# Optimization experiments

Measured on AMD Instinct MI355X. Metric: run time of the kernel, lower is better.

Reference implementation:

```python
import math
import jax, jax.numpy as jnp
from jax import lax

D_MODEL = 1024
BATCH = 2
SEQ = 16384
DEPTH = 2
DEC_BATCH = 8
DEC_SEQ = 16
PAST_LEN = 1024

CHUNK = 64
N_EVEN = (DEPTH + 1) // 2
N_ODD = DEPTH // 2
N_HEADS = 8
KV_HEADS = 2
HEAD_DIM = 64
GROUP = N_HEADS // KV_HEADS
WINDOW = 128
BAND_PREV = WINDOW // CHUNK
ATTN_WIDTH = N_HEADS * HEAD_DIM
KV_WIDTH = KV_HEADS * HEAD_DIM
NUM_BUCKETS = 32
MAX_DISTANCE = 128
POOL_WINDOWS = (2, 4, 8, 16)
POOL_GROUPS = 4
POOL_WIDTH = D_MODEL // 2
POOL_GW = POOL_WIDTH // POOL_GROUPS
POOL_HIST = max(POOL_WINDOWS) - 1
EVEN_IN = ATTN_WIDTH + 2 * KV_WIDTH + POOL_WIDTH
MIX_WIDTH = ATTN_WIDTH + POOL_WIDTH
CONV_WIDTH = 3
CONV_HIST = CONV_WIDTH - 1
D_FF = 4 * D_MODEL
EPS = 1e-6
NEG_INF = -1e30


def rms_norm(x, g):
    xf = x.astype(jnp.float32)
    y = xf * lax.rsqrt(jnp.mean(xf * xf, axis=-1, keepdims=True) + EPS)
    return (y * g.astype(jnp.float32)).astype(x.dtype)


def rel_bucket(rel):
    half = NUM_BUCKETS // 2
    max_exact = half // 2
    n = jnp.abs(rel)
    large = max_exact + (jnp.log(jnp.maximum(n, 1).astype(jnp.float32) / max_exact)
                         / math.log(MAX_DISTANCE / max_exact) * (half - max_exact)).astype(jnp.int32)
    large = jnp.minimum(large, half - 1)
    return jnp.where(rel > 0, half, 0) + jnp.where(n < max_exact, n, large)


def head_bias(rel_bias, rel):
    b = rel_bias[rel_bucket(rel)].astype(jnp.float32)
    q_len, k_len = rel.shape
    return jnp.transpose(b, (2, 0, 1)).reshape(KV_HEADS, GROUP, q_len, k_len)


def sink_softmax(logits, sinks):
    s = sinks.reshape(KV_HEADS, GROUP)[:, :, None, None].astype(jnp.float32)
    m = jnp.maximum(jnp.max(logits, axis=-1, keepdims=True), s)
    e = jnp.exp(logits - m)
    return e / (jnp.sum(e, axis=-1, keepdims=True) + jnp.exp(s - m))


def banded_attention_prompt(q, k, v, sinks, rel_bias):
    B, S = q.shape[:2]
    nc = S // CHUNK
    band = (BAND_PREV + 1) * CHUNK
    qb = q.reshape(B, nc, CHUNK, KV_HEADS, GROUP, HEAD_DIM)
    pad = ((0, 0), (BAND_PREV * CHUNK, 0), (0, 0), (0, 0))
    kc = jnp.pad(k, pad).reshape(B, nc + BAND_PREV, CHUNK, KV_HEADS, HEAD_DIM)
    vc = jnp.pad(v, pad).reshape(B, nc + BAND_PREV, CHUNK, KV_HEADS, HEAD_DIM)
    kb = jnp.concatenate([kc[:, j:j + nc] for j in range(BAND_PREV + 1)], axis=2)
    vb = jnp.concatenate([vc[:, j:j + nc] for j in range(BAND_PREV + 1)], axis=2)
    logits = jnp.einsum('bnqhgd,bnkhd->bnhgqk', qb, kb).astype(jnp.float32) * (HEAD_DIM ** -0.5)
    rel = jnp.arange(band)[None, :] - BAND_PREV * CHUNK - jnp.arange(CHUNK)[:, None]
    bias = head_bias(rel_bias, rel)
    valid = (jnp.arange(nc)[:, None] - BAND_PREV + jnp.arange(band)[None, :] // CHUNK) >= 0
    logits = jnp.where(valid[None, :, None, None, None, :], logits + bias, NEG_INF)
    p = sink_softmax(logits, sinks)
    out = jnp.einsum('bnhgqk,bnkhd->bnqhgd', p.astype(v.dtype), vb)
    return out.reshape(B, S, ATTN_WIDTH)


def window_attention_sample(q, k, v, cache_k, cache_v, sinks, rel_bias):
    B, L = q.shape[:2]
    wc = cache_k.shape[1]
    k_all = jnp.concatenate([cache_k, k], axis=1)
    v_all = jnp.concatenate([cache_v, v], axis=1)
    qh = q.reshape(B, L, KV_HEADS, GROUP, HEAD_DIM)
    logits = jnp.einsum('bqhgd,bkhd->bhgqk', qh, k_all).astype(jnp.float32) * (HEAD_DIM ** -0.5)
    qpos = PAST_LEN + jnp.arange(L)
    kpos = PAST_LEN - wc + jnp.arange(wc + L)
    p = sink_softmax(logits + head_bias(rel_bias, kpos[None, :] - qpos[:, None]), sinks)
    out = jnp.einsum('bhgqk,bkhd->bqhgd', p.astype(v.dtype), v_all)
    return out.reshape(B, L, ATTN_WIDTH), k_all[:, -wc:], v_all[:, -wc:]


def multiscale_pool(u_prev, u, pos0, w_map, scale):
    B, L = u.shape[:2]
    ext = jnp.concatenate([u_prev, u], axis=1)
    cs = jnp.cumsum(ext.astype(jnp.float32), axis=1)
    cs = jnp.pad(cs, ((0, 0), (1, 0), (0, 0)))
    pos = (pos0 + jnp.arange(L)).astype(jnp.float32)[None, :, None]
    uf = u.astype(jnp.float32)
    diffs = []
    for g, w in enumerate(POOL_WINDOWS):
        sl = slice(g * POOL_GW, (g + 1) * POOL_GW)
        s = cs[:, POOL_HIST + 1:, sl] - cs[:, POOL_HIST + 1 - w:POOL_HIST + 1 - w + L, sl]
        cnt = jnp.minimum(pos + 1.0, float(w))
        diffs.append(s / cnt - uf[..., sl])
    d = jnp.stack(diffs, axis=2).astype(u.dtype)
    y = jnp.einsum('blgc,gcd->blgd', d, w_map).reshape(B, L, POOL_WIDTH) * scale
    return y, ext[:, -POOL_HIST:]


def short_conv_mixer(xn, conv_prev, w_in, w_conv, w_out):
    L = xn.shape[1]
    b, c, h = jnp.split(xn @ w_in, 3, axis=-1)
    ext = jnp.concatenate([conv_prev, c * h], axis=1)
    y = sum(w_conv[j] * ext[:, j:j + L] for j in range(CONV_WIDTH))
    return (b * y) @ w_out, ext[:, -CONV_HIST:]


def sq_relu_mlp(xn, w1, w2):
    return jnp.square(jax.nn.relu(xn @ w1)) @ w2


def trunk(x, cache_k, cache_v, st_pool, st_conv, win, pos0, weights):
    (norm_mix, norm_ffn, ffn_w1, ffn_w2, ev_w_in, ev_w_out, q_norm, k_norm, attn_sinks,
     rel_bias, pool_w, pool_scale, conv_w_in, conv_w, conv_w_out) = weights
    prompt = cache_k is None
    B, L = x.shape[:2]
    nk, nv, npool, nconv = [], [], [], []
    for l in range(DEPTH):
        i = l // 2
        xn = rms_norm(x, norm_mix[l])
        if l % 2 == 0:
            q, k, v, u = jnp.split(xn @ ev_w_in[i], [ATTN_WIDTH, ATTN_WIDTH + KV_WIDTH, ATTN_WIDTH + 2 * KV_WIDTH], axis=-1)
            q = rms_norm(q.reshape(B, L, N_HEADS, HEAD_DIM), q_norm[i])
            k = rms_norm(k.reshape(B, L, KV_HEADS, HEAD_DIM), k_norm[i])
            v = v.reshape(B, L, KV_HEADS, HEAD_DIM)
            if prompt:
                a = banded_attention_prompt(q, k, v, attn_sinks[i], rel_bias)
                k_new, v_new = k[:, -win:], v[:, -win:]
                u_prev = jnp.zeros((B, POOL_HIST, POOL_WIDTH), u.dtype)
            else:
                a, k_new, v_new = window_attention_sample(q, k, v, cache_k[i], cache_v[i], attn_sinks[i], rel_bias)
                u_prev = st_pool[i]
            p, pool_new = multiscale_pool(u_prev, u, pos0, pool_w[i], pool_scale[i])
            y = jnp.concatenate([a, p], axis=-1) @ ev_w_out[i]
            nk.append(k_new); nv.append(v_new); npool.append(pool_new)
        else:
            conv_prev = jnp.zeros((B, CONV_HIST, D_MODEL), x.dtype) if prompt else st_conv[i]
            y, conv_new = short_conv_mixer(xn, conv_prev, conv_w_in[i], conv_w[i], conv_w_out[i])
            nconv.append(conv_new)
        x = x + y
        x = x + sq_relu_mlp(rms_norm(x, norm_ffn[l]), ffn_w1[l], ffn_w2[l])
    return x, jnp.stack(nk), jnp.stack(nv), jnp.stack(npool), jnp.stack(nconv)


def setup_inputs(seed: int = 0) -> dict:
    key = jax.random.key(seed)
    ks = jax.random.split(key, 24)
    f32 = jnp.float32
    nrm = lambda k, shape, s: jax.random.normal(k, shape, f32) * s
    win = min(WINDOW, PAST_LEN)
    return {
        'x_prompt': nrm(ks[0], (BATCH, SEQ, D_MODEL), 1.0),
        'x_sample': nrm(ks[1], (DEC_BATCH, DEC_SEQ, D_MODEL), 1.0),
        'cache_k': nrm(ks[2], (N_EVEN, DEC_BATCH, win, KV_HEADS, HEAD_DIM), 1.0),
        'cache_v': nrm(ks[3], (N_EVEN, DEC_BATCH, win, KV_HEADS, HEAD_DIM), 1.0),
        'state_pool': nrm(ks[4], (N_EVEN, DEC_BATCH, POOL_HIST, POOL_WIDTH), 1.0),
        'state_conv': nrm(ks[5], (N_ODD, DEC_BATCH, CONV_HIST, D_MODEL), 1.0),
        'norm_mix': 1.0 + nrm(ks[6], (DEPTH, D_MODEL), 0.05),
        'norm_ffn': 1.0 + nrm(ks[7], (DEPTH, D_MODEL), 0.05),
        'ffn_w1': nrm(ks[8], (DEPTH, D_MODEL, D_FF), D_MODEL ** -0.5),
        'ffn_w2': nrm(ks[9], (DEPTH, D_FF, D_MODEL), D_FF ** -0.5),
        'ev_w_in': nrm(ks[10], (N_EVEN, D_MODEL, EVEN_IN), D_MODEL ** -0.5),
        'ev_w_out': nrm(ks[11], (N_EVEN, MIX_WIDTH, D_MODEL), MIX_WIDTH ** -0.5),
        'q_norm': 1.0 + nrm(ks[12], (N_EVEN, HEAD_DIM), 0.05),
        'k_norm': 1.0 + nrm(ks[13], (N_EVEN, HEAD_DIM), 0.05),
        'attn_sinks': nrm(ks[14], (N_EVEN, N_HEADS), 0.5),
        'rel_bias': nrm(ks[15], (NUM_BUCKETS, N_HEADS), 0.5),
        'pool_w': nrm(ks[16], (N_EVEN, POOL_GROUPS, POOL_GW, POOL_GW), POOL_GW ** -0.5),
        'pool_scale': 1.0 + nrm(ks[17], (N_EVEN, POOL_WIDTH), 0.1),
        'conv_w_in': nrm(ks[18], (N_ODD, D_MODEL, 3 * D_MODEL), D_MODEL ** -0.5),
        'conv_w': nrm(ks[19], (N_ODD, CONV_WIDTH, D_MODEL), 0.5),
        'conv_w_out': nrm(ks[20], (N_ODD, D_MODEL, D_MODEL), D_MODEL ** -0.5),
    }


def reference(x_prompt, x_sample, cache_k, cache_v, state_pool, state_conv, norm_mix, norm_ffn, ffn_w1, ffn_w2,
              ev_w_in, ev_w_out, q_norm, k_norm, attn_sinks, rel_bias, pool_w, pool_scale, conv_w_in, conv_w, conv_w_out):
    weights = (norm_mix, norm_ffn, ffn_w1, ffn_w2, ev_w_in, ev_w_out, q_norm, k_norm, attn_sinks,
               rel_bias, pool_w, pool_scale, conv_w_in, conv_w, conv_w_out)
    win = cache_k.shape[2]
    y_prompt, k_p, v_p, pool_p, conv_p = trunk(x_prompt, None, None, None, None, win, 0, weights)
    y_sample, k_s, v_s, pool_s, conv_s = trunk(x_sample, cache_k, cache_v, state_pool, state_conv, win, PAST_LEN, weights)
    return (y_prompt, y_sample, k_p, v_p, pool_p, conv_p, k_s, v_s, pool_s, conv_s)
```

## Files before the change

kernel.hip:

```cpp
#include <hip/hip_runtime.h>
#include <cstdio>
#include <cstdint>

#define LAS __attribute__((address_space(3)))
#define GAS __attribute__((address_space(1)))
typedef unsigned short bf16;
typedef short bf16x8 __attribute__((ext_vector_type(8)));
typedef short s16x4 __attribute__((ext_vector_type(4)));
typedef float f32x2 __attribute__((ext_vector_type(2)));
typedef float f32x4 __attribute__((ext_vector_type(4)));
typedef float f32x16 __attribute__((ext_vector_type(16)));
typedef unsigned u32x2 __attribute__((ext_vector_type(2)));
typedef unsigned u32x4 __attribute__((ext_vector_type(4)));
typedef __bf16 bf16x2_t __attribute__((ext_vector_type(2)));

#ifndef MK_N_LAUNCHES
#define MK_N_LAUNCHES 1
#endif
constexpr int NPH = 11;
constexpr int N_LAUNCHES = MK_N_LAUNCHES;
static_assert(N_LAUNCHES == 1 || N_LAUNCHES == NPH, "MK_N_LAUNCHES is 1 or 11");

constexpr int DM = 1024, SEQ = 16384, NBATCH = 2, MPR = NBATCH * SEQ, MSR = 128, MT = MPR + MSR, NTILE = 128;
constexpr int EVIN = 1280, DFF = 4096, CIN = 3072;
// ... 10 lines not shown
constexpr size_t WS_W2 = WS_W1 + 8 * MiB;
constexpr size_t WS_WCIN = WS_W2 + 8 * MiB;
constexpr size_t WS_WCOUT = WS_WCIN + 6 * MiB;
constexpr size_t WS_S0 = 32 * MiB;
constexpr size_t WS_S1 = WS_S0 + 65 * MiB;
constexpr size_t WS_QKVU = WS_S1 + 65 * MiB;
constexpr size_t WS_H = WS_QKVU + 81 * MiB;
constexpr size_t WS_W2B = WS_H + 257 * MiB;
constexpr size_t WS_END = WS_W2B + 8 * MiB;
static_assert(WS_WCOUT + 2 * MiB <= WS_S0 && (size_t)MT * 2048 <= 65 * MiB && (size_t)MT * 2560 <= 81 * MiB && (size_t)MT * 8192 <= 257 * MiB && WS_END <= 512 * MiB, "ws map");
static_assert(WS_SS + (size_t)MT * 64 + 128 * 32 * 4 <= WS_POOLW, "ws map ss (+ the sample rows' 32-slot table behind it)");
constexpr int CW_BAR = 4096;

__device__ __forceinline__ unsigned pk2(float lo, float hi) { f32x2 v = {lo, hi}; bf16x2_t b = __builtin_convertvector(v, bf16x2_t); return __builtin_bit_cast(unsigned, b); }
__device__ __forceinline__ u32x4 pk8(f32x4 a, f32x4 b) { u32x4 w; w.x = pk2(a[0], a[1]); w.y = pk2(a[2], a[3]); w.z = pk2(b[0], b[1]); w.w = pk2(b[2], b[3]); return w; }
__device__ __forceinline__ float bf_lo(unsigned w) { return __uint_as_float(w << 16); }
__device__ __forceinline__ float bf_hi(unsigned w) { return __uint_as_float(w & 0xffff0000u); }
__device__ __forceinline__ float sq4(f32x4 v) { return (v[0] * v[0] + v[1] * v[1]) + (v[2] * v[2] + v[3] * v[3]); }
__device__ __forceinline__ float wave_sum(float v) {
#pragma unroll
    for (int o = 1; o < 64; o <<= 1) v += __shfl_xor(v, o);
    return v;
}
__device__ __forceinline__ size_t qk_off(size_t r, int c) { return (r >> 8) * (size_t)(256 * 1280) + (size_t)(c >> 5) * 8192 + (r & 255) * 32 + (c & 31); }
__device__ __forceinline__ size_t be_off(size_t r, int c) { return (r >> 8) * (size_t)(256 * 2048) + (size_t)(c >> 5) * 8192 + (r & 255) * 32 + (c & 31); }
#define LDS_WAIT() asm volatile("s_waitcnt lgkmcnt(0)" ::: "memory")
#define VM_WAIT() asm volatile("s_waitcnt vmcnt(0)" ::: "memory")

namespace pg8 {
constexpr int RVT_UNITS_ = 12;
constexpr int BM = 256, BK = 64, HALF = 128, HTB = HALF * BK * 2, STAGE_BYTES = 8 * HTB, NXCD = 8, WGM = 8;
__host__ __device__ __forceinline__ int lds_byte(int r, int c) { const int st = (r >> 4) * 2 + (c >> 5), rr = r & 15, cc = c & 31, ob = rr * 64 + cc * 2; return st * 1024 + (ob ^ (((ob >> 9) & 1) << 5)); }
__host__ __device__ __forceinline__ void stage_rc(int b, int& R, int& C) { const int st = b / 1024, sb = b % 1024, swz = sb ^ (((sb >> 9) & 1) << 5); R = (st >> 1) * 16 + swz / 64; C = (st & 1) * 32 + (swz % 64) / 2; }
__host__ __device__ __forceinline__ int perm32(int rho) { const int n = rho >> 4, i = rho & 15; return 8 * (i >> 2) + 4 * n + (i & 3); }
struct Unit { int pm, pn, idx; };
struct StaticOrder {
    int nM, nN, nwg, G, c;
    __device__ void init(int nM_, int nN_, int G_, int c_) { nM = nM_; nN = nN_; nwg = nM * nN; G = G_; c = c_; }
    __device__ bool next(int i, Unit& u) const {
        const long L = (long)i * G + c; if (L >= nwg) return false;
        int wgid = (int)L; { const int q = nwg / NXCD, r = nwg % NXCD, xcd = wgid % NXCD, off = wgid / NXCD; wgid = (xcd < r ? xcd * (q + 1) : r * (q + 1) + (xcd - r) * q) + off; }
        const int nig = WGM * nN, gid = wgid / nig, fm = gid * WGM, gsz = (nM - fm) < WGM ? (nM - fm) : WGM;
        u.pm = fm + ((wgid % nig) % gsz); u.pn = (wgid % nig) / gsz; return true;
    }
};
template <int K> struct MapPlain {
    static constexpr int BMODE = 0; static constexpr bool ATILE = false;
    const char* A; const char* Bt;
    __device__ __forceinline__ void ptrs(const Unit& u, const char*& a, size_t& aH, const char*& b, size_t& bH) const {
        a = A + (size_t)u.pm * 256 * K * 2; aH = (size_t)128 * K * 2;
        b = Bt + (size_t)u.pn * 256 * K * 2; bH = (size_t)128 * K * 2; }
};
template <int K> struct MapHead {
    static constexpr int BMODE = 1; static constexpr bool ATILE = false;
    const char* A; const char* Bt;
    __device__ __forceinline__ void ptrs(const Unit& u, const char*& a, size_t& aH, const char*& b, size_t& bH) const {
        a = A + (size_t)u.pm * 256 * K * 2; aH = (size_t)128 * K * 2;
        b = Bt + (size_t)u.pn * 256 * K * 2; bH = (size_t)32 * K * 2; }
};
template <int K> struct MapHeadAT {
    static constexpr int BMODE = 1; static constexpr bool ATILE = true;
    const char* A; const char* Bt;
    __device__ __forceinline__ void ptrs(const Unit& u, const char*& a, size_t& aH, const char*& b, size_t& bH) const {
        a = A + (size_t)u.pm * 256 * K * 2; aH = (size_t)128 * 32 * 2;
        b = Bt + (size_t)u.pn * 256 * K * 2; bH = (size_t)32 * K * 2; }
};
template <int K> struct MapConvIn {
    static constexpr int BMODE = 0; static constexpr bool ATILE = false;
    const char* A; const char* Bt;
    __device__ __forceinline__ void ptrs(const Unit& u, const char*& a, size_t& aH, const char*& b, size_t& bH) const {
        a = A + (size_t)u.pm * 256 * K * 2; aH = (size_t)128 * K * 2;
        if (u.pn < 4) { b = Bt + (size_t)u.pn * 256 * K * 2; bH = (size_t)128 * K * 2; }
        else { b = Bt + (size_t)(1024 + 128 * (u.pn - 4)) * K * 2; bH = (size_t)1024 * K * 2; } }
};

template <int K, class Epi, class Map>
__device__ __forceinline__ void gemm_phase(LAS unsigned char* lds, const Map& MPp, const StaticOrder& S, const Epi& E) {
    int tid = threadIdx.x; asm volatile("" : "+v"(tid));
    const int wid = __builtin_amdgcn_readfirstlane(tid >> 6), lane = tid & 63, wr = wid >> 2, wc = wid & 3, fr = lane & 15, fq = lane >> 4;
    constexpr int nt = K / BK;
    unsigned voffA[2], voffB[2];
#pragma unroll
    for (int i = 0; i < 2; ++i) { int R, C; stage_rc(tid * 16 + i * 8192, R, C);
        const int Rb = (Map::BMODE == 1) ? (64 * (R >> 5) + perm32(R & 31)) : ((R & ~31) + perm32(R & 31));
        voffA[i] = Map::ATILE ? (unsigned)((C >> 5) * 8192 + R * 32 + (C & 31)) * 2u : (unsigned)(R * K + C) * 2u; voffB[i] = (unsigned)(Rb * K + C) * 2u; }
    const size_t kstep = (size_t)(BK * 2), kstepA = Map::ATILE ? (size_t)(256 * 64 * 2) : (size_t)(BK * 2);
    const unsigned ldsw = (unsigned)wid * 1024u;
    const int aoff = lds_byte(wr * 64 + fr, fq * 8), boff = lds_byte(wc * 32 + fr, fq * 8);
#define PG8_SA(b, h) (((b) * 2 + (h)) * HTB)
#define PG8_SB(b, h) ((4 + (b) * 2 + (h)) * HTB)
#define PG8_STAGE(bufoff, gbase, voff) do { _Pragma("unroll") for (int _i = 0; _i < 2; ++_i) \
        __builtin_amdgcn_global_load_lds((const unsigned*)((const char*)(gbase) + (voff)[_i]), (LAS unsigned*)(lds + (bufoff) + ldsw + _i * 8192), 16, 0, 0); } while (0)
#define PG8_LDA(dst, b, h) do { _Pragma("unroll") for (int m = 0; m < 4; ++m) _Pragma("unroll") for (int k = 0; k < 2; ++k) dst[m][k] = *(const LAS bf16x8*)(lds + PG8_SA(b, h) + aoff + m * 2048 + k * 1024); } while (0)
#define PG8_LDB(dst, b, h) do { _Pragma("unroll") for (int n = 0; n < 2; ++n) _Pragma("unroll") for (int k = 0; k < 2; ++k) dst[n][k] = *(const LAS bf16x8*)(lds + PG8_SB(b, h) + boff + n * 2048 + k * 1024); } while (0)
// ... 93 lines not shown
        for (int ai = 0; ai < 2; ++ai)
#pragma unroll
            for (int m = 0; m < 4; ++m) rvs[ai][m] = rinv0[256 * u.pm + 128 * ai + 64 * wr + 16 * m + fr];
#pragma unroll
        for (int ai = 0; ai < 2; ++ai) {
#pragma unroll
            for (int m = 0; m < 4; ++m) {
                const int rt = 128 * ai + 64 * wr + 16 * m + fr; const int r = 256 * u.pm + rt;
                const float rv = rvs[ai][m];
                f32x4 v[2][2];
#pragma unroll
                for (int bj = 0; bj < 2; ++bj)
#pragma unroll
                    for (int n = 0; n < 2; ++n) v[bj][n] = acc[ai][bj][m][n] * rv;
                if (kind <= 1) {
                    float ss = (sq4(v[0][0]) + sq4(v[0][1])) + (sq4(v[1][0]) + sq4(v[1][1]));
                    ss += __shfl_xor(ss, 16); ss += __shfl_xor(ss, 32);
                    const float rn = rsqrtf(ss * (1.0f / 64.0f) + EPS);
#pragma unroll
                    for (int bj = 0; bj < 2; ++bj)
#pragma unroll
                        for (int n = 0; n < 2; ++n) v[bj][n] = v[bj][n] * rn * gv[bj][n];
                }
                bf16* rowp = QKVU + qk_off((size_t)r, cb + 8 * fq);
#pragma unroll
                for (int bj = 0; bj < 2; ++bj) *(u32x4*)(rowp + 8192 * bj) = pk8(v[bj][0], v[bj][1]);
                if (kind == 1 || kind == 2) {
                    float* dst = nullptr;
                    if (ai == 1 && (u.pm & 63) == 63) { const int bb = u.pm >> 6, j = rt - 128; dst = out + (kind == 1 ? O_KP : O_VP) + ((size_t)(bb * 128 + j) * 2 + g) * 64; }
                    if (dst) {
#pragma unroll
                        for (int bj = 0; bj < 2; ++bj)
#pragma unroll
                            for (int n = 0; n < 2; ++n) *(f32x4*)(dst + 32 * bj + 8 * fq + 4 * n) = v[bj][n]; }
                } else if (kind == 3) {
                    const int ucol = 256 * (pn - 3) + 64 * wc + 8 * fq;
                    float* dst = nullptr;
                    if (ai == 1 && (u.pm & 63) == 63 && rt >= 241) { const int bb = u.pm >> 6; dst = out + O_PP + (size_t)(bb * 15 + rt - 241) * 512 + ucol; }
                    if (dst) {
#pragma unroll
                        for (int bj = 0; bj < 2; ++bj)
#pragma unroll
                            for (int n = 0; n < 2; ++n) *(f32x4*)(dst + 32 * bj + 4 * n) = v[bj][n]; }
                }
            }
        }
    }
};
__device__ __forceinline__ f32x4 bf4_lo(u32x4 w) { return (f32x4){bf_lo(w.x), bf_hi(w.x), bf_lo(w.y), bf_hi(w.y)}; }
__device__ __forceinline__ f32x4 bf4_hi(u32x4 w) { return (f32x4){bf_lo(w.z), bf_hi(w.z), bf_lo(w.w), bf_hi(w.w)}; }
template <int MODE> struct EpiResid {
    const float* xin_f; bf16* XR; float* SS; float* yout;
    __device__ __forceinline__ void operator()(AccRef acc, const Unit& u, int wr, int wc, int fr, int fq) const {
        asm volatile("" : "+v"(fr), "+v"(fq));
        const int c0 = 256 * u.pn + 64 * wc + 8 * fq;
        const size_t rbase = (size_t)256 * u.pm + 64 * wr + fr;
        if (MODE == 0) {
#pragma unroll
            for (int ai = 0; ai < 2; ++ai) {
                f32x4 xr[4][2][2];
#pragma unroll
                for (int m = 0; m < 4; ++m)
#pragma unroll
                    for (int bj = 0; bj < 2; ++bj) { const float* p = xin_f + (rbase + 128 * ai + 16 * m) * DM + c0 + 32 * bj; xr[m][bj][0] = *(const f32x4*)p; xr[m][bj][1] = *(const f32x4*)(p + 4); }
#pragma unroll
                for (int m = 0; m < 4; ++m) { const size_t r = rbase + 128 * ai + 16 * m; float ss = 0.f;
#pragma unroll
                    for (int bj = 0; bj < 2; ++bj) { const f32x4 v0 = acc[ai][bj][m][0] + xr[m][bj][0], v1 = acc[ai][bj][m][1] + xr[m][bj][1]; ss += sq4(v0) + sq4(v1);
                        *(u32x4*)(XR + r * DM + c0 + 32 * bj) = pk8(v0, v1); }
                    ss += __shfl_xor(ss, 16); ss += __shfl_xor(ss, 32); if (fq == 0) SS[r * 16 + 4 * u.pn + wc] = ss; }
            }
        } else {
            u32x4 xr[2][4][2];
#pragma unroll
            for (int ai = 0; ai < 2; ++ai)
#pragma unroll
                for (int m = 0; m < 4; ++m)
#pragma unroll
                    for (int bj = 0; bj < 2; ++bj) xr[ai][m][bj] = *(const u32x4*)(XR + (rbase + 128 * ai + 16 * m) * DM + c0 + 32 * bj);
#pragma unroll
            for (int ai = 0; ai < 2; ++ai)
#pragma unroll
                for (int m = 0; m < 4; ++m) { const size_t r = rbase + 128 * ai + 16 * m; float ss = 0.f;
#pragma unroll
                    for (int bj = 0; bj < 2; ++bj) { const f32x4 v0 = acc[ai][bj][m][0] + bf4_lo(xr[ai][m][bj]), v1 = acc[ai][bj][m][1] + bf4_hi(xr[ai][m][bj]);
                        if (MODE == 1) { ss += sq4(v0) + sq4(v1); *(u32x4*)(XR + r * DM + c0 + 32 * bj) = pk8(v0, v1); }
                        else { float* yp = yout + r * DM + c0 + 32 * bj; *(f32x4*)yp = v0; *(f32x4*)(yp + 4) = v1; } }
                    if (MODE == 1) { ss += __shfl_xor(ss, 16); ss += __shfl_xor(ss, 32); if (fq == 0) SS[r * 16 + 4 * u.pn + wc] = ss; } }
        }
    }
};
__device__ __forceinline__ float row_rinv(const float* SS, size_t r, int fq) {
    const f32x4 s4 = *(const f32x4*)(SS + r * 16 + 4 * fq); float s = (s4[0] + s4[1]) + (s4[2] + s4[3]);
    s += __shfl_xor(s, 16); s += __shfl_xor(s, 32);
    return rsqrtf(s * (1.0f / 1024.0f) + EPS);
}
__device__ __forceinline__ void rows_rinv(const float* SS, size_t rbase, int fq, float (&rv)[2][4]) {
    f32x4 s4[2][4];
#pragma unroll
    for (int ai = 0; ai < 2; ++ai)
#pragma unroll
        for (int m = 0; m < 4; ++m) s4[ai][m] = *(const f32x4*)(SS + (rbase + 128 * ai + 16 * m) * 16 + 4 * fq);
#pragma unroll
    for (int ai = 0; ai < 2; ++ai)
#pragma unroll
        for (int m = 0; m < 4; ++m) { float t = (s4[ai][m][0] + s4[ai][m][1]) + (s4[ai][m][2] + s4[ai][m][3]); t += __shfl_xor(t, 16); t += __shfl_xor(t, 32); rv[ai][m] = rsqrtf(t * (1.0f / 1024.0f) + EPS); }
}
struct EpiUp {
    bf16* H; const LAS float* rvt; const float* SS;
// ... 297 lines not shown
#pragma unroll
        for (int ks = 0; ks < 4; ++ks) {
            asm volatile("ds_read_b64_tr_b16 %0,%1 offset:%c2" : "=&v"(lo[ks]) : "v"(vb), "i"(d0 * 4096 + ks * 1024) : "memory");
            asm volatile("ds_read_b64_tr_b16 %0,%1 offset:%c2" : "=&v"(hi[ks]) : "v"(vb), "i"(d0 * 4096 + ks * 1024 + 512) : "memory"); }
        asm volatile("s_waitcnt lgkmcnt(0)" ::: "memory"); __builtin_amdgcn_sched_barrier(0);
#define PK(k) (bf16x8){lo[k][0], lo[k][1], lo[k][2], lo[k][3], hi[k][0], hi[k][1], hi[k][2], hi[k][3]}
        o[d0] = __builtin_amdgcn_mfma_f32_32x32x16_bf16(pa0, PK(0), o[d0], 0, 0, 0);
        o[d0] = __builtin_amdgcn_mfma_f32_32x32x16_bf16(pa1, PK(1), o[d0], 0, 0, 0);
        o[d0] = __builtin_amdgcn_mfma_f32_32x32x16_bf16(pa2, PK(2), o[d0], 0, 0, 0);
        o[d0] = __builtin_amdgcn_mfma_f32_32x32x16_bf16(pa3, PK(3), o[d0], 0, 0, 0);
#undef PK
    }
}
__device__ __forceinline__ void attn_unit(LAS unsigned char* lds, const bf16* QKVU, bf16* MIX, const float* cache_k, const float* cache_v, const float* sinks,
                                          const int samp, const int b, const int c, const int g, const int wid) {
    int tid = threadIdx.x; asm volatile("" : "+v"(tid)); const int lane = tid & 63;
    LAS unsigned char* kl = lds + AT_KL; LAS unsigned char* vl = lds + AT_VL;
    u32x4 kvr[3], vvr[3];
    if (!samp) {
#pragma unroll
        for (int i = 0; i < 3; ++i) {
            const int p = tid + 512 * i, key = p >> 3, ch = p & 7;
            long t = 64 * (c - 2) + key; if (t < 0) t = 0;
            const bf16* rowp = QKVU + qk_off((size_t)b * SEQ + (size_t)t, 512 + 64 * g + 8 * ch);
            kvr[i] = *(const u32x4*)rowp; vvr[i] = *(const u32x4*)(rowp + 4 * 8192);
        }
    } else {
        f32x4 ck[2][2], cv[2][2];
#pragma unroll
        for (int i = 0; i < 2; ++i) { const int p = tid + 512 * i, key = p >> 3, ch = p & 7; const size_t o = ((size_t)(b * 128 + key) * 2 + g) * 64 + 8 * ch;
            ck[i][0] = *(const f32x4*)(cache_k + o); ck[i][1] = *(const f32x4*)(cache_k + o + 4); cv[i][0] = *(const f32x4*)(cache_v + o); cv[i][1] = *(const f32x4*)(cache_v + o + 4); }
        { const int p = tid + 1024, key = p >> 3, ch = p & 7; const int kk = key < 144 ? key - 128 : 0;
          const bf16* rowp = QKVU + (size_t)(MPR + 16 * b + kk) * EVIN;
          kvr[2] = *(const u32x4*)(rowp + 512 + 64 * g + 8 * ch); vvr[2] = *(const u32x4*)(rowp + 640 + 64 * g + 8 * ch);
          if (key >= 144) { kvr[2] = (u32x4){0u, 0u, 0u, 0u}; vvr[2] = kvr[2]; } }
#pragma unroll
        for (int i = 0; i < 2; ++i) { kvr[i] = pk8(ck[i][0], ck[i][1]); vvr[i] = pk8(cv[i][0], cv[i][1]); }
    }
#pragma unroll
    for (int i = 0; i < 3; ++i) {
        const int p = tid + 512 * i, key = p >> 3, ch = p & 7;
        *(LAS u32x4*)(kl + (key >> 6) * 8192 + ch * 1024 + (key & 63) * 16) = kvr[i];
        *(LAS u32x4*)(vl + (key >> 6) * 8192 + (ch >> 2) * 4096 + ((key & 63) >> 4) * 1024 + (key & 15) * 64 + (ch & 3) * 16) = vvr[i];
    }
    const int hl = wid >> 1, qh = wid & 1, r32 = lane & 31, hi = lane >> 5, head = 4 * g + hl;
    const int q = samp ? (r32 & 15) : (32 * qh + r32);
    const size_t qrow = samp ? (size_t)(MPR + 16 * b + (r32 & 15)) : ((size_t)b * SEQ + 64 * c + q);
    const bf16* qp = samp ? QKVU + qrow * EVIN + 64 * head + 8 * hi : QKVU + qk_off(qrow, 64 * head + 8 * hi);
    const int qs2 = samp ? 32 : 8192;
    bf16x8 qr[4];
#pragma unroll
    for (int d0 = 0; d0 < 4; ++d0) qr[d0] = *(const bf16x8*)(qp + 16 * (d0 & 1) + qs2 * (d0 >> 1));
    __syncthreads();
    const LAS float* bt = (const LAS float*)(lds + AT_BIAS) + head * 256 + 63 - q;
    f32x16 p[6];
#pragma unroll
    for (int kt = 0; kt < 6; ++kt)
#pragma unroll
        for (int r = 0; r < 16; ++r) p[kt][r] = bt[32 * kt + crow(r, hi)];
#pragma unroll
    for (int kt = 0; kt < 6; ++kt) {
        const LAS unsigned char* kb = kl + (kt >> 1) * 8192 + hi * 1024 + ((kt & 1) * 32 + r32) * 16;
#pragma unroll
        for (int d0 = 0; d0 < 4; ++d0) { const bf16x8 kf = *(const LAS bf16x8*)(kb + d0 * 2048); p[kt] = __builtin_amdgcn_mfma_f32_32x32x16_bf16(kf, qr[d0], p[kt], 0, 0, 0); }
    }
    const int j0 = samp ? 0 : (c >= 2 ? 0 : 128 - 64 * c), j1 = samp ? 144 : 192;
    if (j0 > 0 || j1 < 192) {
#pragma unroll
        for (int kt = 0; kt < 6; ++kt)
#pragma unroll
            for (int r = 0; r < 16; ++r) { const int j = 32 * kt + crow(r, hi); if (j < j0 || j >= j1) p[kt][r] = -1e30f; }
    }
    const float sk = sinks[head] * LOG2E;
    float mx = sk;
#pragma unroll
// ... 103 lines not shown
        for (int nf = 0; nf < 8; ++nf)
#pragma unroll
            for (int ks = 0; ks < 4; ++ks) wf[nf][ks] = *(const bf16x8*)(wp + (size_t)nf * 16 * 128 + 32 * ks);
    }
    bf16x8 af[4];
#pragma unroll
    for (int ks = 0; ks < 4; ++ks) af[ks] = *(const LAS bf16x8*)(dt + fr * 256 + ((((4 * ks + fq) ^ fr) & 15) << 4));
    const float* scp = pool_scale + 128 * g + 4 * fq;
    bf16* orow = MIX + (row0 + fr) * DM + 512 + 128 * g + 4 * fq;
#pragma unroll
    for (int nf = 0; nf < 8; ++nf) {
        f32x4 acc = {0.f, 0.f, 0.f, 0.f};
#pragma unroll
        for (int ks = 0; ks < 4; ++ks) acc = __builtin_amdgcn_mfma_f32_16x16x32_bf16(wf[nf][ks], af[ks], acc, 0, 0, 0);
        const f32x4 sc = *(const f32x4*)(scp + 16 * nf);
        acc = acc * sc;
        u32x2 w; w.x = pk2(acc[0], acc[1]); w.y = pk2(acc[2], acc[3]);
        *(u32x2*)(orow + 16 * nf) = w;
    }
    LDS_WAIT(); __builtin_amdgcn_wave_barrier();
}

template <int W> __device__ __forceinline__ void pool_seg_loads(const bf16* QKVU, const size_t row0, const int g, const int lane, unsigned (&raw)[W + 15]) {
    const bf16* p = QKVU + qk_off(row0, 768 + 128 * g + 2 * lane);
#pragma unroll
    for (int e = 0; e < 16; ++e) raw[W - 1 + e] = *(const unsigned*)(p + e * 32);
}
template <int W> __device__ __forceinline__ void pool_halo_loads(const bf16* QKVU, const size_t row0, const int g, const int lane, unsigned (&raw)[W + 15]) {
#pragma unroll
    for (int e = 0; e < W - 1; ++e) raw[e] = *(const unsigned*)(QKVU + qk_off(row0 - (size_t)(W - 1 - e), 768 + 128 * g + 2 * lane));
}
template <int W> __device__ __forceinline__ void pool_halo_zero(unsigned (&raw)[W + 15]) {
#pragma unroll
    for (int e = 0; e < W - 1; ++e) raw[e] = 0u;
}
template <int W> __device__ __forceinline__ void pool_compute(LAS unsigned char* lds, bf16* MIX, const float* pool_scale, const unsigned (&raw)[W + 15], const size_t row0, const int t0, const int g, const int wid, const int lane) {
    LAS unsigned char* dt = lds + PL_D + wid * 4096;
    const int fr = lane & 15, fq = lane >> 4;
    float s0 = 0.f, s1 = 0.f;
#pragma unroll
    for (int e = 0; e < W - 1; ++e) { s0 += bf_lo(raw[e]); s1 += bf_hi(raw[e]); }
#pragma unroll
    for (int i = 0; i < 16; ++i) {
        const float u0 = bf_lo(raw[W - 1 + i]), u1 = bf_hi(raw[W - 1 + i]);
        s0 += u0; s1 += u1;
        const int pos = t0 + i; const float ic = 1.0f / (float)((pos + 1) < W ? (pos + 1) : W);
        *(LAS unsigned*)(dt + i * 256 + ((((lane >> 2) ^ i) & 15) << 4) + (lane & 3) * 4) = pk2(s0 * ic - u0, s1 * ic - u1);
        s0 -= bf_lo(raw[i]); s1 -= bf_hi(raw[i]);
    }
    LDS_WAIT(); __builtin_amdgcn_wave_barrier();
    bf16x8 wf[8][4];
    const LAS unsigned char* pw = lds + PL_W + (g & 1) * 32768 + fr * 256;
#pragma unroll
// ... 91 lines not shown
            if (r < I_OUT) { transpose_item<false>(ev_w_out, DM, DM, WOUT, nullptr, scr, r, lane); continue; } r -= I_OUT;
            if (r < I_W1) { transpose_item<true>(ffn_w1, DM, DFF, W1, norm_ffn, scr, r, lane); continue; } r -= I_W1;
            if (r < I_W2) { transpose_item<false>(ffn_w2, DFF, DM, W2, nullptr, scr, r, lane); continue; } r -= I_W2;
            if (r < I_CIN) { transpose_item<true>(conv_w_in, DM, CIN, WCIN, norm_mix + DM, scr, r, lane); continue; } r -= I_CIN;
            if (r < I_COUT) { transpose_item<false>(conv_w_out, DM, DM, WCOUT, nullptr, scr, r, lane); continue; } r -= I_COUT;
            { const int g = r >> 3; transpose_item<false>(pool_w + (size_t)g * 16384, 128, 128, POOLW + (size_t)g * 16384, nullptr, scr, r & 7, lane); }
        }
        for (int m = gw * 4; m < MT; m += NGW * 4) {
            const float* xr = (m < MPR) ? x_prompt + (size_t)m * DM : x_sample + (size_t)(m - MPR) * DM;
            const f32x4* x4 = (const f32x4*)xr + lane;
            f32x4 v[4][4]; float sr[4];
#pragma unroll
            for (int q = 0; q < 4; ++q)
#pragma unroll
                for (int j = 0; j < 4; ++j) v[q][j] = x4[256 * q + 64 * j];
#pragma unroll
            for (int q = 0; q < 4; ++q) { sr[q] = (sq4(v[q][0]) + sq4(v[q][1])) + (sq4(v[q][2]) + sq4(v[q][3])); }
#pragma unroll
            for (int o = 1; o < 64; o <<= 1) {
#pragma unroll
                for (int q = 0; q < 4; ++q) sr[q] += __shfl_xor(sr[q], o); }
            if (lane < 4) { const float sv = lane == 0 ? sr[0] : (lane == 1 ? sr[1] : (lane == 2 ? sr[2] : sr[3])); RINV0[m + lane] = rsqrtf(sv * (1.0f / 1024.0f) + EPS); }
#pragma unroll
            for (int q = 0; q < 4; ++q) { u32x2* o8 = (u32x2*)(S1 + (size_t)(m + q) * DM) + lane;
#pragma unroll
                for (int j = 0; j < 4; ++j) { u32x2 w; w.x = pk2(v[q][j][0], v[q][j][1]); w.y = pk2(v[q][j][2], v[q][j][3]); o8[64 * j] = w; } }
        }
        { const f32x4* ck = (const f32x4*)cache_k; const f32x4* cv = (const f32x4*)cache_v; f32x4* ok = (f32x4*)(out + O_KS); f32x4* ov = (f32x4*)(out + O_VS);
          for (int e = vcu * 512 + tid; e < 2 * 8 * 3584; e += G * 512) { const int which = e / 28672, rem = e % 28672, b = rem / 3584, i = rem % 3584;
              if (which == 0) ok[b * 4096 + i] = ck[b * 4096 + 512 + i]; else ov[b * 4096 + i] = cv[b * 4096 + 512 + i]; } }
    }
    SEAM(0);
    }

    REP(1) {
    if (IN(1)) {
        PH_TID(); KP(kp); unsigned char* ws = kp->ws; float* out = kp->out; const float* q_norm = kp->in[12]; const float* k_norm = kp->in[13];
        bf16* S1 = (bf16*)(ws + WS_S1); bf16* WIN = (bf16*)(ws + WS_WIN); bf16* QKVU = (bf16*)(ws + WS_QKVU); float* RINV0 = (float*)(ws + WS_RINV0);
        { BRowPlain br{WIN, DM, 4}; SEpiInProj SE{QKVU, RINV0, q_norm, k_norm, out};
          sample_gemm<DM, 4, 4>(lds + RING_OFF, S1 + (size_t)MPR * DM, 20, (bx + G / 2) % G, G, br, SE, lane, wave); }
        pg8::MapHead<DM> mp{(const char*)S1, (const char*)WIN}; pg8::StaticOrder S; S.init(NTILE, EVIN / 256, G, bx);
        pg8::EpiInProj E{QKVU, RINV0, q_norm, k_norm, out};
        pg8::gemm_phase<DM, pg8::EpiInProj, pg8::MapHead<DM>>(lds + RING_OFF, mp, S, E);
        { const int nun = NTILE * (EVIN / 256), rem = nun % G, nlate = (rem == 0) ? G : G - rem;
          if (rem == 0 || bx >= rem) {
              const float* norm_ffn = kp->in[7]; const float* ffn_w1 = kp->in[8]; const float* ffn_w2 = kp->in[9];
              bf16* W1B = (bf16*)(out + O_YP); bf16* W2B = (bf16*)(ws + WS_W2B);
              LAS float* scr = (LAS float*)(lds + RING_OFF + wave * 16384);
              constexpr int I_W1 = 16 * 128, I_W2 = 64 * 32;
              for (int it = ((rem == 0) ? bx : bx - rem) * 8 + wave; it < I_W1 + I_W2; it += nlate * 8) {
                  if (it < I_W1) transpose_item<true>(ffn_w1 + (size_t)DM * DFF, DM, DFF, W1B, norm_ffn + DM, scr, it, lane);
                  else transpose_item<false>(ffn_w2 + (size_t)DFF * DM, DFF, DM, W2B, nullptr, scr, it - I_W1, lane); } } }
    }
    SEAM(1);
    }

    REP(2) {
    if (IN(2)) {
        PH_TID(); KP(kp); unsigned char* ws = kp->ws; const float* cache_k = kp->in[2]; const float* cache_v = kp->in[3]; const float* state_pool = kp->in[4];
        const float* attn_sinks = kp->in[14]; const float* rel_bias = kp->in[15]; const float* pool_scale = kp->in[17];
        bf16* QKVU = (bf16*)(ws + WS_QKVU); bf16* POOLW = (bf16*)(ws + WS_POOLW);
        bf16* MIX = (bf16*)(ws + WS_S0);
        { LAS float* bt = (LAS float*)(lds + AT_BIAS);
          for (int e = tid; e < 8 * 256; e += 512) { const int h = e >> 8, idx = e & 255; float v = 0.f;
              if (idx < 255) { const int rel = idx - 191, n = rel < 0 ? -rel : rel; int bk = n < 8 ? n : (33 - __builtin_clz((unsigned)(n * n))); if (bk > 15) bk = 15; if (rel > 0) bk += 16; v = rel_bias[bk * 8 + h] * LOG2E; }
              bt[e] = v; } }
// ... 8 lines not shown
            else un += G;
        }
        for (int pu = vcu; pu < 256; pu += G) pool_unit_prompt(lds, QKVU, MIX, POOLW, pool_scale, (size_t)pu * 128 + wave * 16, wave);
        if (wave == 0) for (int it = (G >= 64) ? vcu - G / 2 : vcu; it >= 0 && it < 32; it += G) pool_item<false>(lds, QKVU, MIX, state_pool, POOLW, pool_scale, 1, (size_t)MPR + (it >> 2) * 16, it >> 2, it & 3, wave);
    }
    SEAM(2);
    }

    REP(3) {
    if (IN(3)) {
        PH_TID(); KP(kp); unsigned char* ws = kp->ws; float* out = kp->out; const float* x_prompt = kp->in[0]; const float* x_sample = kp->in[1];
        bf16* S0 = (bf16*)(ws + WS_S0); bf16* S1 = (bf16*)(ws + WS_S1); bf16* WOUT = (bf16*)(ws + WS_WOUT); float* SS = (float*)(ws + WS_SS); float* XP = out + O_YP; float* XS = out + O_YS;
        pg8::MapHead<DM> mp{(const char*)S0, (const char*)WOUT}; pg8::StaticOrder S; S.init(NTILE, DM / 256, G, bx);
        { BRowPlain br{WOUT, DM, 2}; SEpiResid<1, 2> SE{nullptr, S1, SS + (size_t)MT * 16, nullptr}; sample_gemm<DM, 2, 8>(lds + RING_OFF, S0 + (size_t)MPR * DM, 32, vcu, G, br, SE, lane, wave); }
        pg8::EpiResid<1> E{nullptr, S1, SS, nullptr};
        pg8::gemm_phase<DM, pg8::EpiResid<1>, pg8::MapHead<DM>>(lds + RING_OFF, mp, S, E);
    }
    SEAM(3);
    }
    REP(4) {
    if (IN(4)) {
        PH_TID(); KP(kp); unsigned char* ws = kp->ws; bf16* S1 = (bf16*)(ws + WS_S1); bf16* W1 = (bf16*)(ws + WS_W1); bf16* H = (bf16*)(ws + WS_H); float* SS = (float*)(ws + WS_SS);
        { BRowPlain br{W1, DM, 4}; SEpiUp SE{H, SS + (size_t)MT * 16}; sample_gemm<DM, 4, 4>(lds + RING_OFF, S1 + (size_t)MPR * DM, 64, vcu, G, br, SE, lane, wave); }
        pg8::MapHead<DM> mp{(const char*)S1, (const char*)W1}; pg8::StaticOrder S; S.init(NTILE, DFF / 256, G, bx);
        build_row_scales(lds, S, SS);
        pg8::EpiUp E{H, (const LAS float*)(lds + RVT_OFF), SS};
        pg8::gemm_phase<DM, pg8::EpiUp, pg8::MapHead<DM>>(lds + RING_OFF, mp, S, E);
    }
    SEAM(4);
    }
    REP(5) {
    if (IN(5)) {
        PH_TID(); KP(kp); unsigned char* ws = kp->ws; float* out = kp->out; bf16* S1 = (bf16*)(ws + WS_S1); bf16* W2 = (bf16*)(ws + WS_W2); bf16* H = (bf16*)(ws + WS_H); float* SS = (float*)(ws + WS_SS); float* XP = out + O_YP; float* XS = out + O_YS;
        pg8::MapHeadAT<DFF> mp{(const char*)H, (const char*)W2}; pg8::StaticOrder S; S.init(NTILE, DM / 256, G, bx);
        { BRowPlain br{W2, DFF, 2}; SEpiResid<1, 2> SE{nullptr, S1, SS + (size_t)MT * 16, nullptr}; sample_gemm<DFF, 2, 8>(lds + RING_OFF, H + (size_t)MPR * DFF, 32, vcu, G, br, SE, lane, wave); }
        pg8::EpiResid<1> E{nullptr, S1, SS, nullptr};
        pg8::gemm_phase<DFF, pg8::EpiResid<1>, pg8::MapHeadAT<DFF>>(lds + RING_OFF, mp, S, E);
    }
    SEAM(5);
    }
    REP(6) {
    if (IN(6)) {
        PH_TID(); KP(kp); unsigned char* ws = kp->ws; float* out = kp->out; bf16* S1 = (bf16*)(ws + WS_S1); bf16* WCIN = (bf16*)(ws + WS_WCIN); bf16* BE = (bf16*)(ws + WS_H); float* SS = (float*)(ws + WS_SS);
        pg8::MapConvIn<DM> mp{(const char*)S1, (const char*)WCIN}; pg8::StaticOrder S; S.init(NTILE, CIN / 256, G, bx);
        { BRowConvIn br{WCIN}; SEpiConvIn SE{BE, SS + (size_t)MT * 16, out}; sample_gemm<DM, 3, 4>(lds + RING_OFF, S1 + (size_t)MPR * DM, 64, vcu, G, br, SE, lane, wave); }
        build_row_scales(lds, S, SS);
        pg8::EpiConvIn E{BE, (const LAS float*)(lds + RVT_OFF), SS, out};
        pg8::gemm_phase<DM, pg8::EpiConvIn, pg8::MapConvIn<DM>>(lds + RING_OFF, mp, S, E);
    }
    SEAM(6);
// ... 42 lines not shown
                const f32x4 ba = {bf_lo(bw.x), bf_hi(bw.x), bf_lo(bw.y), bf_hi(bw.y)}, bb = {bf_lo(bw.z), bf_hi(bw.z), bf_lo(bw.w), bf_hi(bw.w)};
                const f32x4 ya = w0a * p2a + w1a * p1a + w2a * ea, yb = w0b * p2b + w1b * p1b + w2b * eb;
                *(u32x4*)(S0 + r * DM + 8 * cg) = pk8(ba * ya, bb * yb);
                p2a = p1a; p2b = p1b; p1a = ea; p1b = eb;
            }
        }
    }
    SEAM(7);
    }
    REP(8) {
    if (IN(8)) {
        PH_TID(); KP(kp); unsigned char* ws = kp->ws; float* out = kp->out; bf16* S0 = (bf16*)(ws + WS_S0); bf16* S1 = (bf16*)(ws + WS_S1); bf16* WCOUT = (bf16*)(ws + WS_WCOUT); float* SS = (float*)(ws + WS_SS); float* XP = out + O_YP; float* XS = out + O_YS;
        pg8::MapHead<DM> mp{(const char*)S0, (const char*)WCOUT}; pg8::StaticOrder S; S.init(NTILE, DM / 256, G, bx);
        { BRowPlain br{WCOUT, DM, 2}; SEpiResid<1, 2> SE{nullptr, S1, SS + (size_t)MT * 16, nullptr}; sample_gemm<DM, 2, 8>(lds + RING_OFF, S0 + (size_t)MPR * DM, 32, vcu, G, br, SE, lane, wave); }
        pg8::EpiResid<1> E{nullptr, S1, SS, nullptr};
        pg8::gemm_phase<DM, pg8::EpiResid<1>, pg8::MapHead<DM>>(lds + RING_OFF, mp, S, E);
    }
    SEAM(8);
    }
    REP(9) {
    if (IN(9)) {
        PH_TID(); KP(kp); unsigned char* ws = kp->ws; bf16* S1 = (bf16*)(ws + WS_S1); bf16* W1 = (bf16*)(kp->out + O_YP); bf16* H = (bf16*)(ws + WS_H); float* SS = (float*)(ws + WS_SS);
        { BRowPlain br{W1, DM, 4}; SEpiUp SE{H, SS + (size_t)MT * 16}; sample_gemm<DM, 4, 4>(lds + RING_OFF, S1 + (size_t)MPR * DM, 64, vcu, G, br, SE, lane, wave); }
        pg8::MapHead<DM> mp{(const char*)S1, (const char*)W1}; pg8::StaticOrder S; S.init(NTILE, DFF / 256, G, bx);
        build_row_scales(lds, S, SS);
        pg8::EpiUp E{H, (const LAS float*)(lds + RVT_OFF), SS};
        pg8::gemm_phase<DM, pg8::EpiUp, pg8::MapHead<DM>>(lds + RING_OFF, mp, S, E);
    }
    SEAM(9);
    }
    if (IN(10)) {
        PH_TID(); KP(kp); unsigned char* ws = kp->ws; float* out = kp->out; bf16* S1 = (bf16*)(ws + WS_S1); bf16* W2 = (bf16*)(ws + WS_W2B); bf16* H = (bf16*)(ws + WS_H); float* XP = out + O_YP; float* XS = out + O_YS;
        pg8::MapHeadAT<DFF> mp{(const char*)H, (const char*)W2}; pg8::StaticOrder S; S.init(NTILE, DM / 256, G, bx);
        { BRowPlain br{W2, DFF, 2}; SEpiResid<2, 2> SE{nullptr, S1, nullptr, XS}; sample_gemm<DFF, 2, 8>(lds + RING_OFF, H + (size_t)MPR * DFF, 32, vcu, G, br, SE, lane, wave); }
        pg8::EpiResid<2> E{nullptr, S1, nullptr, XP};
        pg8::gemm_phase<DFF, pg8::EpiResid<2>, pg8::MapHeadAT<DFF>>(lds + RING_OFF, mp, S, E);
    }
#undef IN
#undef SEAM
#undef KP
#undef WSP
}

extern "C" void kernel_launch(void* const* d_in, const int* in_sizes, int n_in, void* d_out, int out_size, void* d_ws, size_t ws_size, hipStream_t stream) {
    static int grid = 0;
    if (grid == 0) {
        if (n_in != 21 || in_sizes[0] != MPR * DM || (size_t)out_size != O_END || ws_size < WS_END) {
            fprintf(stderr, "kernel_launch: unexpected problem: n_in %d in0 %d out %d ws %zu (need %zu); nothing launched\n", n_in, n_in > 0 ? in_sizes[0] : -1, out_size, ws_size, (size_t)WS_END); grid = -1; return; }
        int dev = 0, cus = 0, per_cu = 0;
        if (hipGetDevice(&dev) != hipSuccess || hipDeviceGetAttribute(&cus, hipDeviceAttributeMultiprocessorCount, dev) != hipSuccess) { fprintf(stderr, "kernel_launch: device query failed\n"); grid = -1; return; }
// ... 18 lines not shown
```

Baseline: 1.488 ms.

## Move K-tiled layout from QKVU buffer to residual S1 buffer

```diff
diff --git a/kernel.hip b/kernel.hip
--- a/kernel.hip
+++ b/kernel.hip
@@ -56,7 +56,6 @@
     for (int o = 1; o < 64; o <<= 1) v += __shfl_xor(v, o);
     return v;
 }
-__device__ __forceinline__ size_t qk_off(size_t r, int c) { return (r >> 8) * (size_t)(256 * 1280) + (size_t)(c >> 5) * 8192 + (r & 255) * 32 + (c & 31); }
 __device__ __forceinline__ size_t be_off(size_t r, int c) { return (r >> 8) * (size_t)(256 * 2048) + (size_t)(c >> 5) * 8192 + (r & 255) * 32 + (c & 31); }
 #define LDS_WAIT() asm volatile("s_waitcnt lgkmcnt(0)" ::: "memory")
 #define VM_WAIT() asm volatile("s_waitcnt vmcnt(0)" ::: "memory")
@@ -100,10 +99,10 @@
         b = Bt + (size_t)u.pn * 256 * K * 2; bH = (size_t)32 * K * 2; }
 };
 template <int K> struct MapConvIn {
-    static constexpr int BMODE = 0; static constexpr bool ATILE = false;
+    static constexpr int BMODE = 0; static constexpr bool ATILE = true;
     const char* A; const char* Bt;
     __device__ __forceinline__ void ptrs(const Unit& u, const char*& a, size_t& aH, const char*& b, size_t& bH) const {
-        a = A + (size_t)u.pm * 256 * K * 2; aH = (size_t)128 * K * 2;
+        a = A + (size_t)u.pm * 256 * K * 2; aH = (size_t)128 * 32 * 2;
         if (u.pn < 4) { b = Bt + (size_t)u.pn * 256 * K * 2; bH = (size_t)128 * K * 2; }
         else { b = Bt + (size_t)(1024 + 128 * (u.pn - 4)) * K * 2; bH = (size_t)1024 * K * 2; } }
 };
@@ -243,9 +242,9 @@
 #pragma unroll
                         for (int n = 0; n < 2; ++n) v[bj][n] = v[bj][n] * rn * gv[bj][n];
                 }
-                bf16* rowp = QKVU + qk_off((size_t)r, cb + 8 * fq);
-#pragma unroll
-                for (int bj = 0; bj < 2; ++bj) *(u32x4*)(rowp + 8192 * bj) = pk8(v[bj][0], v[bj][1]);
+                bf16* rowp = QKVU + (size_t)r * EVIN + cb + 8 * fq;
+#pragma unroll
+                for (int bj = 0; bj < 2; ++bj) *(u32x4*)(rowp + 32 * bj) = pk8(v[bj][0], v[bj][1]);
                 if (kind == 1 || kind == 2) {
                     float* dst = nullptr;
                     if (ai == 1 && (u.pm & 63) == 63) { const int bb = u.pm >> 6, j = rt - 128; dst = out + (kind == 1 ? O_KP : O_VP) + ((size_t)(bb * 128 + j) * 2 + g) * 64; }
@@ -292,20 +291,21 @@
                     ss += __shfl_xor(ss, 16); ss += __shfl_xor(ss, 32); if (fq == 0) SS[r * 16 + 4 * u.pn + wc] = ss; }
             }
         } else {
+            bf16* xt = XR + (size_t)u.pm * 256 * DM + (size_t)(8 * u.pn + 2 * wc) * 8192 + (size_t)(64 * wr + fr) * 32 + 8 * fq;
             u32x4 xr[2][4][2];
 #pragma unroll
             for (int ai = 0; ai < 2; ++ai)
 #pragma unroll
                 for (int m = 0; m < 4; ++m)
 #pragma unroll
-                    for (int bj = 0; bj < 2; ++bj) xr[ai][m][bj] = *(const u32x4*)(XR + (rbase + 128 * ai + 16 * m) * DM + c0 + 32 * bj);
+                    for (int bj = 0; bj < 2; ++bj) xr[ai][m][bj] = *(const u32x4*)(xt + (size_t)(128 * ai + 16 * m) * 32 + 8192 * bj);
 #pragma unroll
             for (int ai = 0; ai < 2; ++ai)
 #pragma unroll
                 for (int m = 0; m < 4; ++m) { const size_t r = rbase + 128 * ai + 16 * m; float ss = 0.f;
 #pragma unroll
                     for (int bj = 0; bj < 2; ++bj) { const f32x4 v0 = acc[ai][bj][m][0] + bf4_lo(xr[ai][m][bj]), v1 = acc[ai][bj][m][1] + bf4_hi(xr[ai][m][bj]);
-                        if (MODE == 1) { ss += sq4(v0) + sq4(v1); *(u32x4*)(XR + r * DM + c0 + 32 * bj) = pk8(v0, v1); }
+                        if (MODE == 1) { ss += sq4(v0) + sq4(v1); *(u32x4*)(xt + (size_t)(128 * ai + 16 * m) * 32 + 8192 * bj) = pk8(v0, v1); }
                         else { float* yp = yout + r * DM + c0 + 32 * bj; *(f32x4*)yp = v0; *(f32x4*)(yp + 4) = v1; } }
                     if (MODE == 1) { ss += __shfl_xor(ss, 16); ss += __shfl_xor(ss, 32); if (fq == 0) SS[r * 16 + 4 * u.pn + wc] = ss; } }
         }
@@ -649,8 +649,8 @@
         for (int i = 0; i < 3; ++i) {
             const int p = tid + 512 * i, key = p >> 3, ch = p & 7;
             long t = 64 * (c - 2) + key; if (t < 0) t = 0;
-            const bf16* rowp = QKVU + qk_off((size_t)b * SEQ + (size_t)t, 512 + 64 * g + 8 * ch);
-            kvr[i] = *(const u32x4*)rowp; vvr[i] = *(const u32x4*)(rowp + 4 * 8192);
+            const bf16* rowp = QKVU + ((size_t)b * SEQ + (size_t)t) * EVIN;
+            kvr[i] = *(const u32x4*)(rowp + 512 + 64 * g + 8 * ch); vvr[i] = *(const u32x4*)(rowp + 640 + 64 * g + 8 * ch);
         }
     } else {
         f32x4 ck[2][2], cv[2][2];
@@ -673,11 +673,10 @@
     const int hl = wid >> 1, qh = wid & 1, r32 = lane & 31, hi = lane >> 5, head = 4 * g + hl;
     const int q = samp ? (r32 & 15) : (32 * qh + r32);
     const size_t qrow = samp ? (size_t)(MPR + 16 * b + (r32 & 15)) : ((size_t)b * SEQ + 64 * c + q);
-    const bf16* qp = samp ? QKVU + qrow * EVIN + 64 * head + 8 * hi : QKVU + qk_off(qrow, 64 * head + 8 * hi);
-    const int qs2 = samp ? 32 : 8192;
+    const bf16* qp = QKVU + qrow * EVIN + 64 * head + 8 * hi;
     bf16x8 qr[4];
 #pragma unroll
-    for (int d0 = 0; d0 < 4; ++d0) qr[d0] = *(const bf16x8*)(qp + 16 * (d0 & 1) + qs2 * (d0 >> 1));
+    for (int d0 = 0; d0 < 4; ++d0) qr[d0] = *(const bf16x8*)(qp + 16 * d0);
     __syncthreads();
     const LAS float* bt = (const LAS float*)(lds + AT_BIAS) + head * 256 + 63 - q;
     f32x16 p[6];
@@ -827,13 +826,14 @@
 }
 
 template <int W> __device__ __forceinline__ void pool_seg_loads(const bf16* QKVU, const size_t row0, const int g, const int lane, unsigned (&raw)[W + 15]) {
-    const bf16* p = QKVU + qk_off(row0, 768 + 128 * g + 2 * lane);
-#pragma unroll
-    for (int e = 0; e < 16; ++e) raw[W - 1 + e] = *(const unsigned*)(p + e * 32);
+    const bf16* p = QKVU + row0 * EVIN + 768 + 128 * g + 2 * lane;
+#pragma unroll
+    for (int e = 0; e < 16; ++e) raw[W - 1 + e] = *(const unsigned*)(p + (size_t)e * EVIN);
 }
 template <int W> __device__ __forceinline__ void pool_halo_loads(const bf16* QKVU, const size_t row0, const int g, const int lane, unsigned (&raw)[W + 15]) {
-#pragma unroll
-    for (int e = 0; e < W - 1; ++e) raw[e] = *(const unsigned*)(QKVU + qk_off(row0 - (size_t)(W - 1 - e), 768 + 128 * g + 2 * lane));
+    const bf16* p = QKVU + row0 * EVIN + 768 + 128 * g + 2 * lane;
+#pragma unroll
+    for (int e = 0; e < W - 1; ++e) raw[e] = *(const unsigned*)(p - (size_t)(W - 1 - e) * EVIN);
 }
 template <int W> __device__ __forceinline__ void pool_halo_zero(unsigned (&raw)[W + 15]) {
 #pragma unroll
@@ -971,9 +971,11 @@
                 for (int q = 0; q < 4; ++q) sr[q] += __shfl_xor(sr[q], o); }
             if (lane < 4) { const float sv = lane == 0 ? sr[0] : (lane == 1 ? sr[1] : (lane == 2 ? sr[2] : sr[3])); RINV0[m + lane] = rsqrtf(sv * (1.0f / 1024.0f) + EPS); }
 #pragma unroll
-            for (int q = 0; q < 4; ++q) { u32x2* o8 = (u32x2*)(S1 + (size_t)(m + q) * DM) + lane;
-#pragma unroll
-                for (int j = 0; j < 4; ++j) { u32x2 w; w.x = pk2(v[q][j][0], v[q][j][1]); w.y = pk2(v[q][j][2], v[q][j][3]); o8[64 * j] = w; } }
+            for (int q = 0; q < 4; ++q) { const int mr = m + q;
+                bf16* o8 = (mr < MPR) ? S1 + (size_t)(mr >> 8) * 256 * DM + (size_t)(lane >> 3) * 8192 + (size_t)(mr & 255) * 32 + 4 * (lane & 7) : S1 + (size_t)mr * DM + 4 * lane;
+                const size_t js = (mr < MPR) ? (size_t)8 * 8192 : (size_t)256;
+#pragma unroll
+                for (int j = 0; j < 4; ++j) { u32x2 w; w.x = pk2(v[q][j][0], v[q][j][1]); w.y = pk2(v[q][j][2], v[q][j][3]); *(u32x2*)(o8 + js * j) = w; } }
         }
         { const f32x4* ck = (const f32x4*)cache_k; const f32x4* cv = (const f32x4*)cache_v; f32x4* ok = (f32x4*)(out + O_KS); f32x4* ov = (f32x4*)(out + O_VS);
           for (int e = vcu * 512 + tid; e < 2 * 8 * 3584; e += G * 512) { const int which = e / 28672, rem = e % 28672, b = rem / 3584, i = rem % 3584;
@@ -988,9 +990,9 @@
         bf16* S1 = (bf16*)(ws + WS_S1); bf16* WIN = (bf16*)(ws + WS_WIN); bf16* QKVU = (bf16*)(ws + WS_QKVU); float* RINV0 = (float*)(ws + WS_RINV0);
         { BRowPlain br{WIN, DM, 4}; SEpiInProj SE{QKVU, RINV0, q_norm, k_norm, out};
           sample_gemm<DM, 4, 4>(lds + RING_OFF, S1 + (size_t)MPR * DM, 20, (bx + G / 2) % G, G, br, SE, lane, wave); }
-        pg8::MapHead<DM> mp{(const char*)S1, (const char*)WIN}; pg8::StaticOrder S; S.init(NTILE, EVIN / 256, G, bx);
+        pg8::MapHeadAT<DM> mp{(const char*)S1, (const char*)WIN}; pg8::StaticOrder S; S.init(NTILE, EVIN / 256, G, bx);
         pg8::EpiInProj E{QKVU, RINV0, q_norm, k_norm, out};
-        pg8::gemm_phase<DM, pg8::EpiInProj, pg8::MapHead<DM>>(lds + RING_OFF, mp, S, E);
+        pg8::gemm_phase<DM, pg8::EpiInProj, pg8::MapHeadAT<DM>>(lds + RING_OFF, mp, S, E);
         { const int nun = NTILE * (EVIN / 256), rem = nun % G, nlate = (rem == 0) ? G : G - rem;
           if (rem == 0 || bx >= rem) {
               const float* norm_ffn = kp->in[7]; const float* ffn_w1 = kp->in[8]; const float* ffn_w2 = kp->in[9];
@@ -1045,10 +1047,10 @@
     if (IN(4)) {
         PH_TID(); KP(kp); unsigned char* ws = kp->ws; bf16* S1 = (bf16*)(ws + WS_S1); bf16* W1 = (bf16*)(ws + WS_W1); bf16* H = (bf16*)(ws + WS_H); float* SS = (float*)(ws + WS_SS);
         { BRowPlain br{W1, DM, 4}; SEpiUp SE{H, SS + (size_t)MT * 16}; sample_gemm<DM, 4, 4>(lds + RING_OFF, S1 + (size_t)MPR * DM, 64, vcu, G, br, SE, lane, wave); }
-        pg8::MapHead<DM> mp{(const char*)S1, (const char*)W1}; pg8::StaticOrder S; S.init(NTILE, DFF / 256, G, bx);
+        pg8::MapHeadAT<DM> mp{(const char*)S1, (const char*)W1}; pg8::StaticOrder S; S.init(NTILE, DFF / 256, G, bx);
         build_row_scales(lds, S, SS);
         pg8::EpiUp E{H, (const LAS float*)(lds + RVT_OFF), SS};
-        pg8::gemm_phase<DM, pg8::EpiUp, pg8::MapHead<DM>>(lds + RING_OFF, mp, S, E);
+        pg8::gemm_phase<DM, pg8::EpiUp, pg8::MapHeadAT<DM>>(lds + RING_OFF, mp, S, E);
     }
     SEAM(4);
     }
@@ -1137,10 +1139,10 @@
     if (IN(9)) {
         PH_TID(); KP(kp); unsigned char* ws = kp->ws; bf16* S1 = (bf16*)(ws + WS_S1); bf16* W1 = (bf16*)(kp->out + O_YP); bf16* H = (bf16*)(ws + WS_H); float* SS = (float*)(ws + WS_SS);
         { BRowPlain br{W1, DM, 4}; SEpiUp SE{H, SS + (size_t)MT * 16}; sample_gemm<DM, 4, 4>(lds + RING_OFF, S1 + (size_t)MPR * DM, 64, vcu, G, br, SE, lane, wave); }
-        pg8::MapHead<DM> mp{(const char*)S1, (const char*)W1}; pg8::StaticOrder S; S.init(NTILE, DFF / 256, G, bx);
+        pg8::MapHeadAT<DM> mp{(const char*)S1, (const char*)W1}; pg8::StaticOrder S; S.init(NTILE, DFF / 256, G, bx);
         build_row_scales(lds, S, SS);
         pg8::EpiUp E{H, (const LAS float*)(lds + RVT_OFF), SS};
-        pg8::gemm_phase<DM, pg8::EpiUp, pg8::MapHead<DM>>(lds + RING_OFF, mp, S, E);
+        pg8::gemm_phase<DM, pg8::EpiUp, pg8::MapHeadAT<DM>>(lds + RING_OFF, mp, S, E);
     }
     SEAM(9);
     }
```

New measurement: 1.485 ms, median of 2. No clear change (-0.2%).
